# Kernel tuning notes

Hardware: AMD Instinct MI355X
Metric: run time of the kernel (lower is better)

The kernel has to match this reference:

```python
"""Hybrid macaron decoder layer (Hymba-style parallel head groups).

Per layer:
  x = x + 1/2 * SwiGLU_1(RMSNorm(x))
  h = RMSNorm(x); [A | B] = split(h @ W_in)
      A: dilated sliding-window softmax attention with ALiBi, LongNet mixture of
         (window, dilation) = (128,1), (512,4), (2048,16), merged by softmax denominators
      B: chunked gated DeltaNet with short causal conv on q/k/v, per-head decay,
         output gated RMSNorm
  x = x + W_out @ concat(A_out, B_out)
  x = x + 1/2 * SwiGLU_2(RMSNorm(x))
final RMSNorm.

Inputs: x (BATCH, SEQ, D_MODEL) float32; per-layer weights stacked on a leading DEPTH axis.
Output: (BATCH, SEQ, D_MODEL).
"""
import jax
import jax.numpy as jnp
from jax import lax
import numpy as np

D_MODEL = 1024
BATCH = 4
SEQ = 4096
DEPTH = 1

ATTN_HEADS = 8
ATTN_HEAD_DIM = 64
ATTN_WIDTH = ATTN_HEADS * ATTN_HEAD_DIM
DILATED_PATTERNS = ((128, 1), (512, 4), (2048, 16))
ATTN_BLOCK = 128
DN_HEADS = 4
DN_HEAD_DIM = 128
DN_WIDTH = DN_HEADS * DN_HEAD_DIM
DN_CHUNK = 64
CONV_WIDTH = 4
MIX_WIDTH = ATTN_WIDTH + DN_WIDTH
IN_SECTIONS = (ATTN_WIDTH, ATTN_WIDTH, ATTN_WIDTH, DN_WIDTH, DN_WIDTH, DN_WIDTH, DN_HEADS, DN_HEADS, DN_WIDTH)
IN_COLS = sum(IN_SECTIONS)
D_FF = 2816
NORM_EPS = 1e-6
L2_EPS = 1e-6
INIT_NOISE = 0.02


def rms_norm(x, gain):
    xf = x.astype(jnp.float32)
    y = xf * lax.rsqrt(jnp.mean(xf * xf, axis=-1, keepdims=True) + NORM_EPS)
    return (y * gain.astype(jnp.float32)).astype(x.dtype)


def swiglu(h, w_gate, w_up, w_down):
    return (jax.nn.silu(h @ w_gate) * (h @ w_up)) @ w_down


def alibi_slopes(n_heads):
    return jnp.asarray(np.array([2.0 ** (-8.0 * (i + 1) / n_heads) for i in range(n_heads)], dtype=np.float32))


def dilated_window_attention(q, k, v, slopes, window, dilation):
    """Causal dilated sliding window: query t attends to t - j*dilation, j = 0..window/dilation.

    q, k, v: (B, S, H, Dh) float32. Keys are gathered by stride: the sequence is split into
    `dilation` residue classes, inside each a plain banded window of window/dilation steps.
    Returns normalised output (B,S,H,Dh), row max (B,S,H), softmax denominator (B,S,H).
    """
    B, S, H, Dh = q.shape
    L = S // dilation
    W = window // dilation
    nb = -(-L // ATTN_BLOCK)
    Lp = nb * ATTN_BLOCK

    def residues(t):
        return t.reshape(B, L, dilation, H, Dh).transpose(0, 2, 3, 1, 4).reshape(B * dilation, H, L, Dh)

    qr = jnp.pad(residues(q), ((0, 0), (0, 0), (0, Lp - L), (0, 0))).reshape(B * dilation, H, nb, ATTN_BLOCK, Dh)

    def band(t):
        t = jnp.pad(residues(t), ((0, 0), (0, 0), (ATTN_BLOCK, Lp - L), (0, 0)))
        t = t.reshape(B * dilation, H, nb + 1, ATTN_BLOCK, Dh)
        return jnp.concatenate([t[:, :, :-1], t[:, :, 1:]], axis=3)

    kb, vb = band(k), band(v)
    s = jnp.einsum('zhnqd,zhnkd->zhnqk', qr, kb) * (Dh ** -0.5)
    qi = jnp.arange(ATTN_BLOCK)[:, None]
    kj = jnp.arange(2 * ATTN_BLOCK)[None, :]
    steps = qi + ATTN_BLOCK - kj
    key_idx = jnp.arange(nb)[:, None, None] * ATTN_BLOCK + kj - ATTN_BLOCK
    valid = (steps >= 0) & (steps <= W) & (key_idx >= 0)
    bias = -slopes[:, None, None, None] * (steps * dilation).astype(jnp.float32)
    s = jnp.where(valid, s + bias, -jnp.inf)
    m = jnp.max(s, axis=-1)
    p = jnp.exp(s - m[..., None])
    l = jnp.sum(p, axis=-1)
    o = jnp.einsum('zhnqk,zhnkd->zhnqd', p, vb) / l[..., None]

    def back(t):
        extra = t.shape[4:]
        t = t.reshape(B, dilation, H, Lp, *extra)[:, :, :, :L]
        perm = (0, 3, 1, 2) + tuple(range(4, 4 + len(extra)))
        return t.transpose(perm).reshape(B, S, H, *extra)

    return back(o), back(m), back(l)


def dilated_attention(q, k, v):
    """LongNet mixture of dilations: outputs weighted by their softmax denominators."""
    slopes = alibi_slopes(q.shape[2])
    outs, maxes, denoms = [], [], []
    for window, dilation in DILATED_PATTERNS:
        o, m, l = dilated_window_attention(q, k, v, slopes, window, dilation)
        outs.append(o)
        maxes.append(m)
        denoms.append(l)
    m_all = jnp.stack(maxes)
    wts = jnp.stack(denoms) * jnp.exp(m_all - jnp.max(m_all, axis=0, keepdims=True))
    return jnp.einsum('pbsh,pbshd->bshd', wts, jnp.stack(outs)) / jnp.sum(wts, axis=0)[..., None]


def gated_delta_rule(q, k, v, beta, g):
    """Chunked gated delta rule, S_t = a_t S_{t-1}(I - b_t k_t k_t^T) + b_t v_t k_t^T, o_t = S_t q_t.

    q, k: (B,S,H,Dk) unit-norm; v: (B,S,H,Dv); beta, g: (B,S,H), g = log a_t <= 0. All float32.
    """
    B, S, H, Dk = q.shape
    Dv = v.shape[-1]
    C = DN_CHUNK
    N = S // C

    def chunks(t):
        return jnp.moveaxis(t.reshape(B, N, C, H, *t.shape[3:]), 3, 1)

    q = chunks(q) * (Dk ** -0.5)
    k, v, beta = chunks(k), chunks(v), chunks(beta)
    g = jnp.cumsum(chunks(g), axis=-1)
    causal = jnp.tril(jnp.ones((C, C), dtype=bool))
    strict = jnp.tril(jnp.ones((C, C), dtype=bool), k=-1)
    decay = jnp.exp(jnp.where(causal, g[..., :, None] - g[..., None, :], -jnp.inf))
    k_beta = k * beta[..., None]
    a_mat = jnp.where(strict, jnp.einsum('bhnck,bhnjk->bhncj', k_beta, k) * decay, 0.0)
    eye = jnp.eye(C, dtype=q.dtype)
    rhs = jnp.concatenate([v * beta[..., None], k_beta * jnp.exp(g)[..., None]], axis=-1)
    sol = lax.linalg.triangular_solve(eye + a_mat, rhs, left_side=True, lower=True)
    u, w = sol[..., :Dv], sol[..., Dv:]
    attn_intra = jnp.where(causal, jnp.einsum('bhnck,bhnjk->bhncj', q, k) * decay, 0.0)

    def step(state, xs):
        q_n, k_n, u_n, w_n, g_n, a_n = xs
        v_new = u_n - jnp.einsum('bhck,bhkv->bhcv', w_n, state)
        o_n = (jnp.einsum('bhck,bhkv->bhcv', q_n * jnp.exp(g_n)[..., None], state)
               + jnp.einsum('bhcj,bhjv->bhcv', a_n, v_new))
        g_last = g_n[..., -1]
        k_dec = k_n * jnp.exp(g_last[..., None] - g_n)[..., None]
        state = state * jnp.exp(g_last)[..., None, None] + jnp.einsum('bhck,bhcv->bhkv', k_dec, v_new)
        return state, o_n

    xs = tuple(jnp.moveaxis(t, 2, 0) for t in (q, k, u, w, g, attn_intra))
    state0 = jnp.zeros((B, H, Dk, Dv), q.dtype)
    _, o = lax.scan(step, state0, xs)
    return o.transpose(1, 0, 3, 2, 4).reshape(B, S, H, Dv)


def hybrid_mixer(h, w_in, conv_w, a_log, dt_bias, dn_norm, w_out):
    """h: (B,S,D) normalised input -> (B,S,D) mixed output."""
    B, S, _ = h.shape
    f32 = jnp.float32
    split_points = np.cumsum(IN_SECTIONS)[:-1].tolist()
    aq, ak, av, dq, dk, dv, beta_raw, decay_raw, gate = jnp.split(h @ w_in, split_points, axis=-1)

    def attn_heads(t):
        return t.reshape(B, S, ATTN_HEADS, ATTN_HEAD_DIM).astype(f32)

    attn = dilated_attention(attn_heads(aq), attn_heads(ak), attn_heads(av))
    attn = attn.reshape(B, S, ATTN_WIDTH).astype(h.dtype)

    qkv = jnp.concatenate([dq, dk, dv], axis=-1)
    qkv_pad = jnp.pad(qkv, ((0, 0), (CONV_WIDTH - 1, 0), (0, 0)))
    conv = qkv_pad[:, 0:S] * conv_w[0]
    for j in range(1, CONV_WIDTH):
        conv = conv + qkv_pad[:, j:j + S] * conv_w[j]
    dq, dk, dv = jnp.split(jax.nn.silu(conv).astype(f32), 3, axis=-1)

    def dn_heads(t):
        return t.reshape(B, S, DN_HEADS, DN_HEAD_DIM)

    def l2n(t):
        return t * lax.rsqrt(jnp.sum(t * t, axis=-1, keepdims=True) + L2_EPS)

    beta = jax.nn.sigmoid(beta_raw.astype(f32))
    g = -jnp.exp(a_log.astype(f32)) * jax.nn.softplus(decay_raw.astype(f32) + dt_bias.astype(f32))
    o = gated_delta_rule(l2n(dn_heads(dq)), l2n(dn_heads(dk)), dn_heads(dv), beta, g)
    o = (o * lax.rsqrt(jnp.mean(o * o, axis=-1, keepdims=True) + NORM_EPS) * dn_norm.astype(f32)
         * jax.nn.silu(dn_heads(gate.astype(f32))))
    dn = o.reshape(B, S, DN_WIDTH).astype(h.dtype)

    return jnp.concatenate([attn, dn], axis=-1) @ w_out


def setup_inputs(seed: int = 0) -> dict:
    key = jax.random.key(seed)
    ks = jax.random.split(key, 17)
    f32 = jnp.float32
    L = DEPTH

    def normal(k, shape, scale):
        return jax.random.normal(k, shape, f32) * scale

    def gain(k, shape):
        return 1.0 + INIT_NOISE * jax.random.normal(k, shape, f32)

    dt = jnp.exp(jax.random.uniform(ks[9], (L, DN_HEADS), f32, float(np.log(1e-3)), float(np.log(1e-1))))
    return {
        "x": normal(ks[0], (BATCH, SEQ, D_MODEL), 1.0),
        "norm_ffn1": gain(ks[1], (L, D_MODEL)),
        "ffn1_gate": normal(ks[2], (L, D_MODEL, D_FF), D_MODEL ** -0.5),
        "ffn1_up": normal(ks[3], (L, D_MODEL, D_FF), D_MODEL ** -0.5),
        "ffn1_down": normal(ks[4], (L, D_FF, D_MODEL), D_FF ** -0.5),
        "norm_mix": gain(ks[5], (L, D_MODEL)),
        "w_in": normal(ks[6], (L, D_MODEL, IN_COLS), D_MODEL ** -0.5),
        "conv_w": normal(ks[7], (L, CONV_WIDTH, 3 * DN_WIDTH), CONV_WIDTH ** -0.5),
        "a_log": jnp.log(jax.random.uniform(ks[8], (L, DN_HEADS), f32, 1.0, 16.0)),
        "dt_bias": dt + jnp.log(-jnp.expm1(-dt)),
        "dn_norm": gain(ks[10], (L, DN_HEAD_DIM)),
        "w_out": normal(ks[11], (L, MIX_WIDTH, D_MODEL), MIX_WIDTH ** -0.5),
        "norm_ffn2": gain(ks[12], (L, D_MODEL)),
        "ffn2_gate": normal(ks[13], (L, D_MODEL, D_FF), D_MODEL ** -0.5),
        "ffn2_up": normal(ks[14], (L, D_MODEL, D_FF), D_MODEL ** -0.5),
        "ffn2_down": normal(ks[15], (L, D_FF, D_MODEL), D_FF ** -0.5),
        "norm_final": gain(ks[16], (D_MODEL,)),
    }


def reference(x, norm_ffn1, ffn1_gate, ffn1_up, ffn1_down, norm_mix, w_in, conv_w, a_log, dt_bias,
              dn_norm, w_out, norm_ffn2, ffn2_gate, ffn2_up, ffn2_down, norm_final):
    for i in range(DEPTH):
        x = x + 0.5 * swiglu(rms_norm(x, norm_ffn1[i]), ffn1_gate[i], ffn1_up[i], ffn1_down[i])
        x = x + hybrid_mixer(rms_norm(x, norm_mix[i]), w_in[i], conv_w[i], a_log[i], dt_bias[i],
                             dn_norm[i], w_out[i])
        x = x + 0.5 * swiglu(rms_norm(x, norm_ffn2[i]), ffn2_gate[i], ffn2_up[i], ffn2_down[i])
    return rms_norm(x, norm_final)
```

## Files before the change

### kernel.hip

```cpp
#include <hip/hip_runtime.h>
#include <hip/hip_cooperative_groups.h>
#include <cstdio>
#include <cstdint>
namespace cg = cooperative_groups;
namespace pg8 {
#define PG8_LAS __attribute__((address_space(3)))
typedef unsigned short bf16_t;
typedef short bf16x8 __attribute__((ext_vector_type(8)));
typedef float f32x4 __attribute__((ext_vector_type(4)));
typedef unsigned u32x4 __attribute__((ext_vector_type(4)));
constexpr int BM = 256, BK = 64, HALF = 128, HTB = HALF * BK * 2  , STAGE_BYTES = 8 * HTB, NXCD = 8, WGM = 8;

__host__ __device__ __forceinline__ int lds_byte(int r, int c) { const int st = (r >> 4) * 2 + (c >> 5), rr = r & 15, cc = c & 31, ob = rr * 64 + cc * 2; return st * 1024 + (ob ^ (((ob >> 9) & 1) << 5)); }
__host__ __device__ __forceinline__ void stage_rc(int b, int& R, int& C) { const int st = b / 1024, sb = b % 1024, swz = sb ^ (((sb >> 9) & 1) << 5); R = (st >> 1) * 16 + swz / 64; C = (st & 1) * 32 + (swz % 64) / 2; }
__host__ __device__ __forceinline__ int perm32(int rho) { const int n = rho >> 4, i = rho & 15; return 8 * (i >> 2) + 4 * n + (i & 3); }

struct Unit { int pm, pn; };
struct Gemm { const bf16_t* A; const bf16_t* Bt; int M, N, K; };

struct StaticOrder {
    int nM, nN, nwg, G, c;
    __host__ __device__ void init(int M, int N, int G_, int c_) { nM = M / BM; nN = N / BM; nwg = nM * nN; G = G_; c = c_; }
    __host__ __device__ bool next(int i, Unit& u) const {
        const long L = (long)i * G + c; if (L >= nwg) return false;
        int wgid = (int)L; { const int q = nwg / NXCD, r = nwg % NXCD, xcd = wgid % NXCD, off = wgid / NXCD; wgid = (xcd < r ? xcd * (q + 1) : r * (q + 1) + (xcd - r) * q) + off; }
        const int nig = WGM * nN, gid = wgid / nig, fm = gid * WGM, gsz = (nM - fm) < WGM ? (nM - fm) : WGM;
        u.pm = fm + ((wgid % nig) % gsz); u.pn = (wgid % nig) / gsz; return true;
    }
    __device__ __forceinline__ void a_ready(const Unit&) const {}
    __device__ __forceinline__ void done(const Unit&) const {}
};

__device__ __forceinline__ unsigned cvt_pk_bf16(float lo, float hi) { unsigned r; asm volatile("v_cvt_pk_bf16_f32 %0, %1, %2" : "=v"(r) : "v"(lo), "v"(hi)); return r; }
__device__ __forceinline__ float silu_f(float g) { return g * __builtin_amdgcn_rcpf(1.0f + __expf(-g)); }
struct EpiSwiGLU {
    static constexpr bool PERM = true, AFTER_DRAIN = false;
    bf16_t* O; int ldc;
    __device__ __forceinline__ void operator()(const f32x4 (&acc)[2][2][4][2], const Unit& u, int wr, int wc, int fr, int fq) const {
        const int row0 = u.pm * BM + wr * 64 + fr; const int col0 = u.pn * 128 + wc * 32 + 8 * fq;
#pragma unroll
        for (int ai = 0; ai < 2; ++ai)
#pragma unroll
            for (int m = 0; m < 4; ++m) { bf16_t* rowp = O + (size_t)(row0 + ai * HALF + m * 16) * ldc + col0;
                const f32x4 g0 = acc[ai][0][m][0], g1 = acc[ai][0][m][1], u0 = acc[ai][1][m][0], u1 = acc[ai][1][m][1];
                u32x4 w;
                w.x = cvt_pk_bf16(silu_f(g0[0]) * u0[0], silu_f(g0[1]) * u0[1]); w.y = cvt_pk_bf16(silu_f(g0[2]) * u0[2], silu_f(g0[3]) * u0[3]);
                w.z = cvt_pk_bf16(silu_f(g1[0]) * u1[0], silu_f(g1[1]) * u1[1]); w.w = cvt_pk_bf16(silu_f(g1[2]) * u1[2], silu_f(g1[3]) * u1[3]);
                *(u32x4*)rowp = w; }
    }
};
struct EpiRes {
    static constexpr bool PERM = false, AFTER_DRAIN = false;
    const float* base; float* out; int ldc; float scale;
    __device__ __forceinline__ void operator()(const f32x4 (&acc)[2][2][4][2], const Unit& u, int wr, int wc, int fr, int fq) const {
        const int row0 = u.pm * BM + wr * 64 + fr; const int col0 = u.pn * BM + wc * 32 + 4 * fq;
#pragma unroll
        for (int ai = 0; ai < 2; ++ai)
#pragma unroll
            for (int m = 0; m < 4; ++m) { const size_t off = (size_t)(row0 + ai * HALF + m * 16) * ldc + col0;
#pragma unroll
                for (int bj = 0; bj < 2; ++bj)
#pragma unroll
                    for (int n = 0; n < 2; ++n) { const f32x4 b = *(const f32x4*)(base + off + bj * HALF + n * 16); *(f32x4*)(out + off + bj * HALF + n * 16) = b + acc[ai][bj][m][n] * scale; }
                asm volatile("" ::: "memory"); }
    }
};
struct EpiProj {
    static constexpr bool PERM = true, AFTER_DRAIN = false;
    bf16_t* Qh; bf16_t* KVh; bf16_t* P2;
    __device__ __forceinline__ void operator()(const f32x4 (&acc)[2][2][4][2], const Unit& u, int wr, int wc, int fr, int fq) const {
        const int row0 = u.pm * BM + wr * 64 + fr;
#pragma unroll
        for (int ai = 0; ai < 2; ++ai)
#pragma unroll
            for (int m = 0; m < 4; ++m) { const int row = row0 + ai * HALF + m * 16, bb = row >> 12, t = row & 4095;
#pragma unroll
                for (int bj = 0; bj < 2; ++bj) { const int col = u.pn * BM + bj * HALF + wc * 32 + 8 * fq;
                    bf16_t* dst;
                    if (u.pn < 6) { const int sec = col >> 9, hc = col & 511, hh = hc >> 6, d = hc & 63; const size_t rt = (size_t)(bb * 8 + hh) * 4096 + t;
                        dst = (sec == 0) ? Qh + rt * 64 + d : KVh + rt * 128 + (sec - 1) * 64 + d; }
                    else dst = P2 + (size_t)row * 2048 + (col - 1536);
                    const f32x4 v0 = acc[ai][bj][m][0], v1 = acc[ai][bj][m][1]; u32x4 w;
                    w.x = cvt_pk_bf16(v0[0], v0[1]); w.y = cvt_pk_bf16(v0[2], v0[3]); w.z = cvt_pk_bf16(v1[0], v1[1]); w.w = cvt_pk_bf16(v1[2], v1[3]);
                    *(u32x4*)dst = w; } }
    }
};
struct EpiStoreBf16 {
    static constexpr bool PERM = true, AFTER_DRAIN = false;
    bf16_t* O; int ldc;
    __device__ __forceinline__ void operator()(const f32x4 (&acc)[2][2][4][2], const Unit& u, int wr, int wc, int fr, int fq) const {
        const int row0 = u.pm * BM + wr * 64 + fr; const int col0 = u.pn * BM + wc * 32 + 8 * fq;
#pragma unroll
        for (int ai = 0; ai < 2; ++ai)
#pragma unroll
            for (int m = 0; m < 4; ++m) { bf16_t* rowp = O + (size_t)(row0 + ai * HALF + m * 16) * ldc + col0;
#pragma unroll
                for (int bj = 0; bj < 2; ++bj) { const f32x4 v0 = acc[ai][bj][m][0], v1 = acc[ai][bj][m][1]; u32x4 w;
                    w.x = cvt_pk_bf16(v0[0], v0[1]); w.y = cvt_pk_bf16(v0[2], v0[3]); w.z = cvt_pk_bf16(v1[0], v1[1]); w.w = cvt_pk_bf16(v1[2], v1[3]);
                    *(u32x4*)(rowp + bj * HALF) = w; } }
    }
};
template <class Epi, class Sched, bool ALIGN_EPI = false, bool SP2 = false>
__device__ __forceinline__ void gemm_phase(PG8_LAS unsigned char* lds, const Gemm g, const Sched& S, const Epi& E) {
    const int tid = threadIdx.x, wid = __builtin_amdgcn_readfirstlane(tid >> 6), lane = tid & 63, wr = wid >> 2, wc = wid & 3, fr = lane & 15, fq = lane >> 4;
    const int K = g.K, nt = K / BK;
    unsigned voffA[2], voffB[2];
#pragma unroll
    for (int i = 0; i < 2; ++i) { int R, C; stage_rc(tid * 16 + i * 8192, R, C); const int Rb = Epi::PERM ? ((R & ~31) + perm32(R & 31)) : R;
        voffA[i] = (unsigned)(R * K + C) * 2u; voffB[i] = (unsigned)(Rb * K + C) * 2u; }
    const size_t kstep = (size_t)(BK * 2);
    const size_t hstep = (size_t)HALF * K * 2;
    const size_t tstep = 2 * hstep;
    const unsigned ldsw = (unsigned)wid * 1024u;
    const int aoff = lds_byte(wr * 64 + fr, fq * 8), boff = lds_byte(wc * 32 + fr, fq * 8);
#define PG8_SA(b, h) (((b) * 2 + (h)) * HTB)
// ... 72 lines not shown
            PG8_WAIT_V(6); PG8_BAR; PG8_MMA(1, 1, At, B1); PG8_BAR;
            }
        }
        if constexpr (ALIGN_EPI) { if (wr == 0) PG8_BAR; }
        if constexpr (!Epi::AFTER_DRAIN) { E(acc, cur, wr, wc, fr, fq); S.done(cur); }
        if (!has_next) break;
#pragma unroll
        for (int a = 0; a < 2; ++a)
#pragma unroll
            for (int b = 0; b < 2; ++b)
#pragma unroll
                for (int m = 0; m < 4; ++m)
#pragma unroll
                    for (int n = 0; n < 2; ++n) acc[a][b][m][n] = (f32x4){0.f, 0.f, 0.f, 0.f};
        cur = nxt; cA = nA; cB = nB; ++ui;
        if constexpr (ALIGN_EPI) { if (wr == 1) PG8_BAR; }
    }
    PG8_WAIT_V(0);
    if constexpr (!ALIGN_EPI) { if (wr == 0) PG8_BAR; }
    PG8_BAR;
    if constexpr (Epi::AFTER_DRAIN) { E.fused(acc, cur, wr, wc, fr, fq, lds, wid, lane); S.done(cur); }
#undef PG8_SA
#undef PG8_SB
#undef PG8_STAGE
#undef PG8_LDA
#undef PG8_LDB
#undef PG8_MMA
#undef PG8_WAIT_V
#undef PG8_WAIT_L
#undef PG8_BAR
#undef PG8_SCHED
}
}
constexpr int M = 16384, D = 1024, FF = 2816, NGU = 5632, NIN = 3584, SEQ = 4096;
constexpr int WIN_COLS = 3592;
constexpr size_t MiB = 1u << 20;
constexpr size_t WS_CTL = 0, CTL_BYTES = 65536;
constexpr size_t WS_WIN = 1 * MiB, WS_WOUT = 8 * MiB, WS_WGU2 = 10 * MiB, WS_WD2 = 21 * MiB;
constexpr size_t WS_XN = 27 * MiB;
constexpr size_t WS_ACT = 59 * MiB;
constexpr size_t WS_QH = 123 * MiB, WS_KVH = 139 * MiB;
constexpr int P2LD = 2048;
constexpr size_t WS_BD = 171 * MiB;
constexpr size_t WS_EG = 172 * MiB;
constexpr size_t WS_DN = 184 * MiB;
constexpr size_t WS_WGU1 = 184 * MiB, WS_WD1 = 195 * MiB;
constexpr size_t WS_QG = WS_DN, WS_KD = WS_DN + 16 * MiB, WS_U = WS_DN + 32 * MiB, WS_W = WS_DN + 48 * MiB, WS_A = WS_DN + 64 * MiB;
constexpr size_t WS_END = 256 * MiB;
constexpr int LDS_BYTES = 147456;
constexpr int NWAVES = 8;

#define GAS __attribute__((address_space(1)))
#define LAS __attribute__((address_space(3)))
typedef unsigned short bf16;
typedef unsigned v4u __attribute__((ext_vector_type(4)));
typedef unsigned v2u __attribute__((ext_vector_type(2)));
typedef float f32x4 __attribute__((ext_vector_type(4)));
typedef float f32x2 __attribute__((ext_vector_type(2)));
#define LDS_WAIT() asm volatile("s_waitcnt lgkmcnt(0)" ::: "memory")
__device__ __forceinline__ unsigned f2bf(float f) { unsigned u = __builtin_bit_cast(unsigned, f); return (u + 0x7fffu + ((u >> 16) & 1u)) >> 16; }
__device__ __forceinline__ unsigned pk2(float lo, float hi) { return f2bf(lo) | (f2bf(hi) << 16); }
__device__ __forceinline__ float bflo(unsigned u) { return __uint_as_float(u << 16); }
__device__ __forceinline__ float bfhi(unsigned u) { return __uint_as_float(u & 0xffff0000u); }
__device__ __forceinline__ float bf2f(bf16 v) { return __uint_as_float(((unsigned)v) << 16); }
__device__ __forceinline__ float wave_sum(float v) {
#pragma unroll
    for (int o = 1; o < 64; o <<= 1) v += __shfl_xor(v, o);
    return v;
}
__device__ __forceinline__ float wave_max(float v) {
#pragma unroll
    for (int o = 1; o < 64; o <<= 1) v = fmaxf(v, __shfl_xor(v, o));
    return v;
}

__device__ __forceinline__ int opq(int v) { asm volatile("" : "+v"(v)); return v; }
struct Args { const float* in[17]; float* out; unsigned char* ws; };

__device__ __forceinline__ void transpose_item(const float* src, int srcN, int srccol0, bf16* dst, int dstK, int dstrow0, int k0, LAS float* scr, int lane) {
#pragma unroll 8
    for (int i = 0; i < 32; ++i) { const int kk = 2 * i + (lane >> 5); scr[kk * 33 + (lane & 31)] = src[(size_t)(k0 + kk) * srcN + srccol0 + (lane & 31)]; }
    LDS_WAIT(); asm volatile("" ::: "memory");
    const int c = lane & 7;
#pragma unroll
    for (int j = 0; j < 4; ++j) { const int n = (lane >> 3) + 8 * j; const LAS float* s = scr + (8 * c) * 33 + n;
        v4u o; o.x = pk2(s[0 * 33], s[1 * 33]); o.y = pk2(s[2 * 33], s[3 * 33]); o.z = pk2(s[4 * 33], s[5 * 33]); o.w = pk2(s[6 * 33], s[7 * 33]);
        *(v4u*)(dst + (size_t)(dstrow0 + n) * dstK + k0 + 8 * c) = o; }
    LDS_WAIT(); asm volatile("" ::: "memory");
}
__device__ __forceinline__ void tr_gu(const float* gate, const float* up, bf16* dst, int r, LAS float* scr, int lane) {
    const int nblk = NGU / 32, kb = r / nblk, nb = r % nblk, dstrow0 = nb * 32, pn = dstrow0 >> 8, within = dstrow0 & 255;
    transpose_item(within < 128 ? gate : up, FF, pn * 128 + (within & 127), dst, D, dstrow0, kb * 64, scr, lane);
}
__device__ __forceinline__ void tr_plain(const float* src, int K, int N, bf16* dst, int r, LAS float* scr, int lane) {
    const int nblk = N / 32, kb = r / nblk, nb = r % nblk;
    transpose_item(src, N, nb * 32, dst, K, nb * 32, kb * 64, scr, lane);
}
__device__ __forceinline__ void tr_win(const float* src, bf16* dst, int r, LAS float* scr, int lane) {
    const int nblk = NIN / 32, kb = r / nblk, nb = r % nblk, dstrow0 = nb * 32;
    transpose_item(src, WIN_COLS, dstrow0 + (dstrow0 >= 3072 ? 8 : 0), dst, D, dstrow0, kb * 64, scr, lane);
}

__device__ __forceinline__ void rms_row(const float* xrow, const float* gain, int lane, f32x4 (&v)[4]) {
    const f32x4* xr = (const f32x4*)xrow + lane; const f32x4* gr = (const f32x4*)gain + lane;
    float s = 0.f;
#pragma unroll
    for (int j = 0; j < 4; ++j) { v[j] = xr[64 * j]; s += (v[j].x * v[j].x + v[j].y * v[j].y) + (v[j].z * v[j].z + v[j].w * v[j].w); }
    const float rs = 1.0f / sqrtf(wave_sum(s) * (1.f / D) + 1e-6f);
#pragma unroll
    for (int j = 0; j < 4; ++j) { const f32x4 g = gr[64 * j]; v[j] = v[j] * rs * g; }
}
__device__ __forceinline__ void store_row_bf16(bf16* orow, int lane, const f32x4 (&v)[4]) {
    v2u* o8 = (v2u*)orow + lane;
#pragma unroll
    for (int j = 0; j < 4; ++j) { v2u w; w.x = pk2(v[j].x, v[j].y); w.y = pk2(v[j].z, v[j].w); o8[64 * j] = w; }
}

__device__ __forceinline__ int kperm(int x) { return 8 * ((x & 15) >> 2) + 4 * (x >> 4) + (x & 3); }
typedef short bf16x8 __attribute__((ext_vector_type(8)));
typedef __bf16 bf16x2_t __attribute__((ext_vector_type(2)));
__device__ __forceinline__ unsigned cvtpk(float lo, float hi) { f32x2 v = {lo, hi}; bf16x2_t b = __builtin_convertvector(v, bf16x2_t); return __builtin_bit_cast(unsigned, b); }
constexpr int PQ = 0, PK = 17408, PVB = 34816, PKB = 53248, PAS = 71680, PTS = 88320, PMS = 104960, PTB = 121600, PGC = 130816;
__device__ __forceinline__ void dn_prep_item(const Args& a, LAS unsigned char* L8, int ch, int tid, int lane, int wave) {
    unsigned char* ws = a.ws;
    const bf16* PROJ = (const bf16*)(ws + WS_ACT);
    const float* BD = (const float*)(ws + WS_BD);
    const float* conv_w = a.in[7]; const float* a_log = a.in[8]; const float* dt_bias = a.in[9];
    const int bh = ch >> 6, n = ch & 63, b = bh >> 2, h = bh & 3;
    const int tok0 = b * SEQ + n * 64;
    LAS float* As = (LAS float*)(L8 + PAS); LAS float* Ts = (LAS float*)(L8 + PTS); LAS float* Ms = (LAS float*)(L8 + PMS);
    LAS float* gcs = (LAS float*)(L8 + PGC); LAS float* bts = gcs + 64;
    const int jl = lane & 15, kq = lane >> 4;
    unsigned raw[11][3];
// ... 241 lines not shown
        sc_load(R0, ws, c0, t, qtr); sc_write(R0, L8, t);
        sc_load(R1, ws, c0 + 1, t, qtr); sc_load(R2, ws, c0 + 2, t, qtr); sc_load(R0, ws, c0 + 3, t, qtr);
        SC_BARRIER();
        for (int n = 0; n < 63; n += 3) {
            sc_write(R1, L8 + ((n + 1) & 1) * SC_BUF, t);
            sc_load(R1, ws, c0 + (n + 4 < 63 ? n + 4 : 63), t, qtr);
            SC_BARRIER();
            sc_write(R2, L8 + ((n + 2) & 1) * SC_BUF, t);
            sc_load(R2, ws, c0 + (n + 5 < 63 ? n + 5 : 63), t, qtr);
            SC_BARRIER();
            sc_write(R0, L8 + ((n + 3) & 1) * SC_BUF, t);
            sc_load(R0, ws, c0 + (n + 6 < 63 ? n + 6 : 63), t, qtr);
            SC_BARRIER();
        }
        SC_BARRIER();
    } else if (wave == 6) {
        SC_BARRIER();
        for (int n = 0; n < 64; ++n) SC_BARRIER();
    } else {
        bf16* MIX = (bf16*)(ws + WS_XN);
        SC_BARRIER();
        for (int n = 0; n < 64; ++n) { if (n > 0) sc_out_tile(L8, MIX, b, h, qtr, n - 1, lane); SC_BARRIER(); }
        sc_out_tile(L8, MIX, b, h, qtr, 63, lane);
    }
    __syncthreads();
}

typedef float f32x16 __attribute__((ext_vector_type(16)));
typedef short s16x4 __attribute__((ext_vector_type(4)));
__device__ __forceinline__ s16x4 vtr(const LAS unsigned char* p) { return __builtin_bit_cast(s16x4, __builtin_amdgcn_ds_read_tr16_b64_v4i16((LAS s16x4*)p)); }
constexpr int KVP = 144;
constexpr int KV_BYTES = 384 * KVP;
constexpr size_t WS_ML = 173 * MiB;
__device__ __forceinline__ void attn_item(const bf16* Qh, const bf16* KVh, bf16* PROJ, float* ML, LAS unsigned char* L8, int item, int tid, int lane, int wave) {
    asm volatile("" : "+v"(lane));
    const int bh = item / 48, rem = item - bh * 48, p = rem >> 4, sub = rem & 15;
    const int b = bh >> 3, h = bh & 7;
    const int dsh = 2 * p, dil = 1 << dsh, nsh = 4 - dsh;
    const int r = sub >> nsh, qb = sub & ((1 << nsh) - 1);
    const int base = 256 * qb;
    const bf16* KVb = KVh + (size_t)(bh * 4096 + r) * 128;
#pragma unroll
    for (int i = 0; i < 12; ++i) { const int id = tid + 512 * i, row = id >> 4, ch = id & 15, idx = base - 128 + row;
        v4u kv = (v4u){0u, 0u, 0u, 0u};
        if (idx >= 0) kv = *(const v4u*)(KVb + (size_t)(dil * idx) * 128 + ch * 8);
        *(LAS v4u*)(L8 + ((ch & 8) ? KV_BYTES : 0) + row * KVP + (ch & 7) * 16) = kv; }
    const int ql = lane & 31, kh = lane >> 5;
    const int tq = r + dil * (base + 32 * wave + ql);
    const size_t tokq = (size_t)b * SEQ + tq;
    bf16x8 qf[4];
#pragma unroll
    for (int s = 0; s < 4; ++s) qf[s] = *(const bf16x8*)(Qh + ((size_t)bh * 4096 + tq) * 64 + 16 * s + 8 * kh);
    __syncthreads();
    f32x16 sc[5];
    {
        const LAS unsigned char* Kp = L8 + (32 * wave + ql) * KVP + kh * 16;
        bf16x8 kf[2][4];
#pragma unroll
        for (int s = 0; s < 4; ++s) kf[0][s] = *(const LAS bf16x8*)(Kp + s * 32);
#pragma unroll
        for (int kt = 0; kt < 5; ++kt) {
            if (kt + 1 < 5) {
#pragma unroll
                for (int s = 0; s < 4; ++s) kf[(kt + 1) & 1][s] = *(const LAS bf16x8*)(Kp + (kt + 1) * 32 * KVP + s * 32); }
            __builtin_amdgcn_sched_barrier(0);
            f32x16 acc = {};
// ... 131 lines not shown
    }
    __syncthreads();
}

__global__ void __launch_bounds__(NWAVES * 64, 2) fwd_megakernel(Args a) {
    extern __shared__ __attribute__((aligned(16))) unsigned char lds[];
    cg::grid_group grid = cg::this_grid();
    LAS unsigned char* L8 = (LAS unsigned char*)lds;
    LAS float* L = (LAS float*)lds;
    const int tid = threadIdx.x, lane = tid & 63, wave = __builtin_amdgcn_readfirstlane(tid >> 6);
    const int G = gridDim.x, gw = blockIdx.x * NWAVES + wave, NGW = G * NWAVES;
    unsigned char* ws = a.ws;
    unsigned* ctl = (unsigned*)(ws + WS_CTL);
    const float* x = a.in[0];
    bf16* XN = (bf16*)(ws + WS_XN); bf16* ACT = (bf16*)(ws + WS_ACT); bf16* PROJ = ACT; bf16* MIX = XN;
    bf16* Wgu1 = (bf16*)(ws + WS_WGU1); bf16* Wd1 = (bf16*)(ws + WS_WD1); bf16* Win = (bf16*)(ws + WS_WIN); bf16* Wout = (bf16*)(ws + WS_WOUT);
    bf16* Wgu2 = (bf16*)(ws + WS_WGU2); bf16* Wd2 = (bf16*)(ws + WS_WD2);
    float* out = a.out;
    volatile LAS unsigned* xbst = (volatile LAS unsigned*)(L8 + LDS_BYTES - 64);
    if (tid < 2) xbst[tid] = 0u;
    __syncthreads();
    XcdBarrier bar = xcd_barrier_post(ctl + 1024, xbst);
#define GSYNC() xcd_barrier(bar)

    {
        const int lane = opq(tid) & 63;
        LAS float* scr = L + wave * 4096;
        constexpr int I_GU = (D / 64) * (NGU / 32), I_D = (FF / 64) * (D / 32), I_IN = (D / 64) * (NIN / 32), I_O = (D / 64) * (D / 32);
        constexpr int NITEMS = 2 * I_GU + 2 * I_D + I_IN + I_O;
        for (int it = gw; it < NITEMS; it += NGW) {
            int r = it;
            if (r < I_GU) { tr_gu(a.in[2], a.in[3], Wgu1, r, scr, lane); continue; } r -= I_GU;
            if (r < I_D) { tr_plain(a.in[4], FF, D, Wd1, r, scr, lane); continue; } r -= I_D;
            if (r < I_IN) { tr_win(a.in[6], Win, r, scr, lane); continue; } r -= I_IN;
            if (r < I_O) { tr_plain(a.in[11], D, D, Wout, r, scr, lane); continue; } r -= I_O;
            if (r < I_GU) { tr_gu(a.in[13], a.in[14], Wgu2, r, scr, lane); continue; } r -= I_GU;
            tr_plain(a.in[15], FF, D, Wd2, r, scr, lane);
        }
        for (int m = gw; m < M; m += NGW) { f32x4 v[4]; rms_row(x + (size_t)m * D, a.in[1], lane, v); store_row_bf16(XN + (size_t)m * D, lane, v); }
    }
    grid.sync();
    {
        pg8::Gemm g{XN, Wgu1, M, NGU, D}; pg8::StaticOrder S; S.init(M, NGU, G, (int)blockIdx.x);
        pg8::EpiSwiGLU E{ACT, FF};
        pg8::gemm_phase<pg8::EpiSwiGLU, pg8::StaticOrder, true, true>(L8, g, S, E);
    }
    GSYNC();
    {
        pg8::Gemm g{ACT, Wd1, M, D, FF}; pg8::StaticOrder S; S.init(M, D, G, (int)blockIdx.x);
        pg8::EpiRes E{x, out, D, 0.5f};
        pg8::gemm_phase<pg8::EpiRes, pg8::StaticOrder, true, true>(L8, g, S, E);
    }
    GSYNC();
    {
        const int lane = opq(tid) & 63;
        const float* w_in = a.in[6]; float* BD = (float*)(ws + WS_BD);
        for (int m = gw; m < M; m += NGW) {
            f32x4 v[4]; rms_row(out + (size_t)m * D, a.in[5], lane, v); store_row_bf16(XN + (size_t)m * D, lane, v);
            float acc[8];
#pragma unroll
            for (int o = 0; o < 8; ++o) acc[o] = 0.f;
#pragma unroll
            for (int j = 0; j < 4; ++j)
#pragma unroll
                for (int i = 0; i < 4; ++i) { const int k = 4 * (lane + 64 * j) + i; const f32x4 w0 = *(const f32x4*)(w_in + (size_t)k * WIN_COLS + 3072), w1 = *(const f32x4*)(w_in + (size_t)k * WIN_COLS + 3076);
                    const float hv = v[j][i];
                    acc[0] += hv * w0.x; acc[1] += hv * w0.y; acc[2] += hv * w0.z; acc[3] += hv * w0.w; acc[4] += hv * w1.x; acc[5] += hv * w1.y; acc[6] += hv * w1.z; acc[7] += hv * w1.w; }
#pragma unroll
            for (int o = 0; o < 8; ++o) acc[o] = wave_sum(acc[o]);
            if (lane == 0) { *(f32x4*)(BD + (size_t)m * 8) = (f32x4){acc[0], acc[1], acc[2], acc[3]}; *(f32x4*)(BD + (size_t)m * 8 + 4) = (f32x4){acc[4], acc[5], acc[6], acc[7]}; }
        }
    }
    GSYNC();
    {
        pg8::Gemm g{XN, Win, M, NIN, D}; pg8::StaticOrder S; S.init(M, NIN, G, (int)blockIdx.x);
        pg8::EpiProj E{(bf16*)(ws + WS_QH), (bf16*)(ws + WS_KVH), PROJ};
        pg8::gemm_phase<pg8::EpiProj, pg8::StaticOrder, true, true>(L8, g, S, E);
    }
    GSYNC();
    { const int tid_ = opq(tid); for (int ch = blockIdx.x; ch < 1024; ch += G) dn_prep_item(a, L8, ch, tid_, tid_ & 63, wave); }
    GSYNC();
    {
        const int tid_ = opq(tid), lane = tid_ & 63;
        for (int it = blockIdx.x; it < 64; it += G) dn_scan_mfma(a, L8, it, tid_, lane, wave);
        float* ML = (float*)(ws + WS_ML);
        if ((int)blockIdx.x >= 64 || G <= 64) {
            const int nb = (G > 64) ? G - 64 : G, j0 = (G > 64) ? (int)blockIdx.x - 64 : (int)blockIdx.x;
            for (int item = j0; item < 1536; item += nb) attn_item((const bf16*)(ws + WS_QH), (const bf16*)(ws + WS_KVH), PROJ, ML, L8, item, tid, lane, wave);
        }
    }
    GSYNC();
    {
        const int lane = opq(tid) & 63;
        const float* dn_norm = a.in[10];
        for (int m = gw; m < M; m += NGW) {
            bf16* op = MIX + (size_t)m * 1024 + 512 + 8 * lane; const bf16* gp = PROJ + (size_t)m * P2LD + 1536 + 8 * lane;
            const v4u ow = *(const v4u*)op, gwv = *(const v4u*)gp;
            float o[8] = {bflo(ow.x), bfhi(ow.x), bflo(ow.y), bfhi(ow.y), bflo(ow.z), bfhi(ow.z), bflo(ow.w), bfhi(ow.w)};
            float gt[8] = {bflo(gwv.x), bfhi(gwv.x), bflo(gwv.y), bfhi(gwv.y), bflo(gwv.z), bfhi(gwv.z), bflo(gwv.w), bfhi(gwv.w)};
            float ss = 0.f;
#pragma unroll
            for (int i = 0; i < 8; ++i) ss += o[i] * o[i];
            ss += __shfl_xor(ss, 1); ss += __shfl_xor(ss, 2); ss += __shfl_xor(ss, 4); ss += __shfl_xor(ss, 8);
            const float rs = 1.0f / sqrtf(ss * (1.f / 128.f) + 1e-6f);
            const int d0 = (8 * lane) & 127;
            float r[8];
#pragma unroll
            for (int i = 0; i < 8; ++i) r[i] = o[i] * rs * dn_norm[d0 + i] * (gt[i] / (1.f + __expf(-gt[i])));
            v4u w; w.x = pk2(r[0], r[1]); w.y = pk2(r[2], r[3]); w.z = pk2(r[4], r[5]); w.w = pk2(r[6], r[7]);
            *(v4u*)op = w;
            {
                const int ha = lane >> 3;
                const float* ml = (const float*)(ws + WS_ML) + ((size_t)m * 8 + ha) * 6;
                const f32x2 a0 = *(const f32x2*)ml, a1 = *(const f32x2*)(ml + 2), a2 = *(const f32x2*)(ml + 4);
                const float mm = fmaxf(a0.x, fmaxf(a1.x, a2.x));
                const float w0 = a0.y * __builtin_amdgcn_exp2f(a0.x - mm), w1 = a1.y * __builtin_amdgcn_exp2f(a1.x - mm), w2 = a2.y * __builtin_amdgcn_exp2f(a2.x - mm);
                const float iw = 1.0f / (w0 + w1 + w2);
                const bf16* pp = PROJ + (size_t)m * P2LD + 8 * lane;
                const v4u p0 = *(const v4u*)pp, p1 = *(const v4u*)(pp + 512), p2 = *(const v4u*)(pp + 1024);
                float rr[8];
                rr[0] = w0 * bflo(p0.x) + w1 * bflo(p1.x) + w2 * bflo(p2.x); rr[1] = w0 * bfhi(p0.x) + w1 * bfhi(p1.x) + w2 * bfhi(p2.x);
                rr[2] = w0 * bflo(p0.y) + w1 * bflo(p1.y) + w2 * bflo(p2.y); rr[3] = w0 * bfhi(p0.y) + w1 * bfhi(p1.y) + w2 * bfhi(p2.y);
                rr[4] = w0 * bflo(p0.z) + w1 * bflo(p1.z) + w2 * bflo(p2.z); rr[5] = w0 * bfhi(p0.z) + w1 * bfhi(p1.z) + w2 * bfhi(p2.z);
                rr[6] = w0 * bflo(p0.w) + w1 * bflo(p1.w) + w2 * bflo(p2.w); rr[7] = w0 * bfhi(p0.w) + w1 * bfhi(p1.w) + w2 * bfhi(p2.w);
                v4u wa; wa.x = pk2(rr[0] * iw, rr[1] * iw); wa.y = pk2(rr[2] * iw, rr[3] * iw); wa.z = pk2(rr[4] * iw, rr[5] * iw); wa.w = pk2(rr[6] * iw, rr[7] * iw);
                *(v4u*)(MIX + (size_t)m * 1024 + 8 * lane) = wa;
            }
        }
    }
    GSYNC();
    {
        pg8::Gemm g{MIX, Wout, M, D, D}; pg8::StaticOrder S; S.init(M, D, G, (int)blockIdx.x);
        pg8::EpiRes E{out, out, D, 1.0f};
        pg8::gemm_phase<pg8::EpiRes, pg8::StaticOrder, true, true>(L8, g, S, E);
    }
    GSYNC();
    { const int ln = opq(tid) & 63; for (int m = gw; m < M; m += NGW) { f32x4 v[4]; rms_row(out + (size_t)m * D, a.in[12], ln, v); store_row_bf16(XN + (size_t)m * D, ln, v); } }
    GSYNC();
    {
        pg8::Gemm g{XN, Wgu2, M, NGU, D}; pg8::StaticOrder S; S.init(M, NGU, G, (int)blockIdx.x);
        pg8::EpiSwiGLU E{ACT, FF};
        pg8::gemm_phase<pg8::EpiSwiGLU, pg8::StaticOrder, true, true>(L8, g, S, E);
    }
    GSYNC();
    {
        pg8::Gemm g{ACT, Wd2, M, D, FF}; pg8::StaticOrder S; S.init(M, D, G, (int)blockIdx.x);
        pg8::EpiRes E{out, out, D, 0.5f};
        pg8::gemm_phase<pg8::EpiRes, pg8::StaticOrder, true, true>(L8, g, S, E);
    }
    GSYNC();
    const int lnf = opq(tid) & 63;
    for (int m = gw; m < M; m += NGW) {
        f32x4 v[4]; rms_row(out + (size_t)m * D, a.in[16], lnf, v);
        f32x4* o = (f32x4*)(out + (size_t)m * D) + lnf;
#pragma unroll
        for (int j = 0; j < 4; ++j) o[64 * j] = v[j];
    }
}

extern "C" void kernel_launch(void* const* d_in, const int* in_sizes, int n_in, void* d_out, int out_size, void* d_ws, size_t ws_size, hipStream_t stream) {
    static int grid = 0;
    if (grid == 0) {
        if (n_in != 17 || in_sizes[0] != M * D || out_size != M * D || ws_size < WS_END) { fprintf(stderr, "kernel_launch: unexpected shapes (n_in %d in0 %d out %d ws %zu)\n", n_in, n_in > 0 ? in_sizes[0] : -1, out_size, ws_size); grid = -1; return; }
        int dev = 0, cus = 0, per_cu = 0;
        hipGetDevice(&dev); hipDeviceGetAttribute(&cus, hipDeviceAttributeMultiprocessorCount, dev);
        if (hipFuncSetAttribute((const void*)fwd_megakernel, hipFuncAttributeMaxDynamicSharedMemorySize, LDS_BYTES) != hipSuccess) { fprintf(stderr, "kernel_launch: hipFuncSetAttribute failed\n"); grid = -1; return; }
        if (hipOccupancyMaxActiveBlocksPerMultiprocessor(&per_cu, (const void*)fwd_megakernel, NWAVES * 64, LDS_BYTES) != hipSuccess || per_cu < 1) { fprintf(stderr, "kernel_launch: occupancy query says %d blocks/CU\n", per_cu); (void)hipGetLastError(); per_cu = 1; }
        grid = cus * 1;
        fprintf(stderr, "kernel_launch: cus %d per_cu %d grid %d\n", cus, per_cu, grid);
    }
    if (grid < 0) return;
    hipMemsetAsync((char*)d_ws + WS_CTL, 0, CTL_BYTES, stream);
    Args a{};
    for (int i = 0; i < 17; ++i) a.in[i] = (const float*)d_in[i];
    a.out = (float*)d_out; a.ws = (unsigned char*)d_ws;
    void* args[] = {&a};
    hipError_t e = hipLaunchCooperativeKernel((const void*)fwd_megakernel, dim3(grid), dim3(NWAVES * 64), args, LDS_BYTES, stream);
    if (e != hipSuccess) fprintf(stderr, "cooperative launch failed: %s (grid %d)\n", hipGetErrorString(e), grid);
}
```

Measured before the change: 1.118 ms.

## Fold RMSNorm into GEMM epilogues and weights, removing standalone norm phases

```diff
diff --git a/kernel.hip b/kernel.hip
--- a/kernel.hip
+++ b/kernel.hip
@@ -33,54 +33,74 @@
 
 __device__ __forceinline__ unsigned cvt_pk_bf16(float lo, float hi) { unsigned r; asm volatile("v_cvt_pk_bf16_f32 %0, %1, %2" : "=v"(r) : "v"(lo), "v"(hi)); return r; }
 __device__ __forceinline__ float silu_f(float g) { return g * __builtin_amdgcn_rcpf(1.0f + __expf(-g)); }
-struct EpiSwiGLU {
+__device__ __forceinline__ float row_rs(const float* SS, int row) {
+    const f32x4* sp = (const f32x4*)(SS + (size_t)row * 16); const f32x4 a = sp[0], b = sp[1], c = sp[2], d = sp[3];
+    const float s = ((a[0] + a[1]) + (a[2] + a[3])) + ((b[0] + b[1]) + (b[2] + b[3])) + ((c[0] + c[1]) + (c[2] + c[3])) + ((d[0] + d[1]) + (d[2] + d[3]));
+    return 1.0f / sqrtf(s * (1.0f / 1024.0f) + 1e-6f);
+}
+template <bool RS> struct EpiSwiGLU {
     static constexpr bool PERM = true, AFTER_DRAIN = false;
-    bf16_t* O; int ldc;
+    bf16_t* O; int ldc; const float* SS;
     __device__ __forceinline__ void operator()(const f32x4 (&acc)[2][2][4][2], const Unit& u, int wr, int wc, int fr, int fq) const {
         const int row0 = u.pm * BM + wr * 64 + fr; const int col0 = u.pn * 128 + wc * 32 + 8 * fq;
 #pragma unroll
         for (int ai = 0; ai < 2; ++ai)
 #pragma unroll
-            for (int m = 0; m < 4; ++m) { bf16_t* rowp = O + (size_t)(row0 + ai * HALF + m * 16) * ldc + col0;
-                const f32x4 g0 = acc[ai][0][m][0], g1 = acc[ai][0][m][1], u0 = acc[ai][1][m][0], u1 = acc[ai][1][m][1];
+            for (int m = 0; m < 4; ++m) { const int row = row0 + ai * HALF + m * 16; bf16_t* rowp = O + (size_t)row * ldc + col0;
+                const float rs = RS ? row_rs(SS, row) : 1.0f;
+                const f32x4 g0 = acc[ai][0][m][0] * rs, g1 = acc[ai][0][m][1] * rs, u0 = acc[ai][1][m][0] * rs, u1 = acc[ai][1][m][1] * rs;
                 u32x4 w;
                 w.x = cvt_pk_bf16(silu_f(g0[0]) * u0[0], silu_f(g0[1]) * u0[1]); w.y = cvt_pk_bf16(silu_f(g0[2]) * u0[2], silu_f(g0[3]) * u0[3]);
                 w.z = cvt_pk_bf16(silu_f(g1[0]) * u1[0], silu_f(g1[1]) * u1[1]); w.w = cvt_pk_bf16(silu_f(g1[2]) * u1[2], silu_f(g1[3]) * u1[3]);
                 *(u32x4*)rowp = w; }
     }
 };
-struct EpiRes {
+template <bool XB> struct EpiRes {
     static constexpr bool PERM = false, AFTER_DRAIN = false;
-    const float* base; float* out; int ldc; float scale;
+    const float* base; float* out; int ldc; float scale; bf16_t* xb; float* SS;
     __device__ __forceinline__ void operator()(const f32x4 (&acc)[2][2][4][2], const Unit& u, int wr, int wc, int fr, int fq) const {
         const int row0 = u.pm * BM + wr * 64 + fr; const int col0 = u.pn * BM + wc * 32 + 4 * fq;
 #pragma unroll
         for (int ai = 0; ai < 2; ++ai)
 #pragma unroll
-            for (int m = 0; m < 4; ++m) { const size_t off = (size_t)(row0 + ai * HALF + m * 16) * ldc + col0;
+            for (int m = 0; m < 4; ++m) { const int row = row0 + ai * HALF + m * 16; const size_t off = (size_t)row * ldc + col0; float ss = 0.f;
 #pragma unroll
                 for (int bj = 0; bj < 2; ++bj)
 #pragma unroll
-                    for (int n = 0; n < 2; ++n) { const f32x4 b = *(const f32x4*)(base + off + bj * HALF + n * 16); *(f32x4*)(out + off + bj * HALF + n * 16) = b + acc[ai][bj][m][n] * scale; }
+                    for (int n = 0; n < 2; ++n) { const f32x4 b = *(const f32x4*)(base + off + bj * HALF + n * 16); const f32x4 v = b + acc[ai][bj][m][n] * scale; *(f32x4*)(out + off + bj * HALF + n * 16) = v;
+                        if (XB) { ss += (v[0] * v[0] + v[1] * v[1]) + (v[2] * v[2] + v[3] * v[3]);
+                            unsigned lo = cvt_pk_bf16(v[0], v[1]), hi = cvt_pk_bf16(v[2], v[3]); unsigned long long pk = ((unsigned long long)hi << 32) | lo;
+                            *(unsigned long long*)(xb + off + bj * HALF + n * 16) = pk; } }
+                if (XB) { ss += __shfl_xor(ss, 16); ss += __shfl_xor(ss, 32); if (fq == 0) SS[(size_t)row * 16 + u.pn * 4 + wc] = ss; }
                 asm volatile("" ::: "memory"); }
     }
 };
 struct EpiProj {
     static constexpr bool PERM = true, AFTER_DRAIN = false;
-    bf16_t* Qh; bf16_t* KVh; bf16_t* P2;
+    bf16_t* Qh; bf16_t* KVh; bf16_t* P2; float* BD; const float* SS;
     __device__ __forceinline__ void operator()(const f32x4 (&acc)[2][2][4][2], const Unit& u, int wr, int wc, int fr, int fq) const {
         const int row0 = u.pm * BM + wr * 64 + fr;
+        if (u.pn == 14) {
+            if (wc == 0 && fq == 0) {
+#pragma unroll
+                for (int ai = 0; ai < 2; ++ai)
+#pragma unroll
+                    for (int m = 0; m < 4; ++m) { const int row = row0 + ai * HALF + m * 16; const float rs = row_rs(SS, row);
+                        *(f32x4*)(BD + (size_t)row * 8) = acc[ai][0][m][0] * rs; *(f32x4*)(BD + (size_t)row * 8 + 4) = acc[ai][0][m][1] * rs; }
+            }
+            return;
+        }
 #pragma unroll
         for (int ai = 0; ai < 2; ++ai)
 #pragma unroll
-            for (int m = 0; m < 4; ++m) { const int row = row0 + ai * HALF + m * 16, bb = row >> 12, t = row & 4095;
+            for (int m = 0; m < 4; ++m) { const int row = row0 + ai * HALF + m * 16, bb = row >> 12, t = row & 4095; const float rs = row_rs(SS, row);
 #pragma unroll
                 for (int bj = 0; bj < 2; ++bj) { const int col = u.pn * BM + bj * HALF + wc * 32 + 8 * fq;
                     bf16_t* dst;
                     if (u.pn < 6) { const int sec = col >> 9, hc = col & 511, hh = hc >> 6, d = hc & 63; const size_t rt = (size_t)(bb * 8 + hh) * 4096 + t;
                         dst = (sec == 0) ? Qh + rt * 64 + d : KVh + rt * 128 + (sec - 1) * 64 + d; }
                     else dst = P2 + (size_t)row * 2048 + (col - 1536);
-                    const f32x4 v0 = acc[ai][bj][m][0], v1 = acc[ai][bj][m][1]; u32x4 w;
+                    const f32x4 v0 = acc[ai][bj][m][0] * rs, v1 = acc[ai][bj][m][1] * rs; u32x4 w;
                     w.x = cvt_pk_bf16(v0[0], v0[1]); w.y = cvt_pk_bf16(v0[2], v0[3]); w.z = cvt_pk_bf16(v1[0], v1[1]); w.w = cvt_pk_bf16(v1[2], v1[3]);
                     *(u32x4*)dst = w; } }
     }
@@ -219,11 +239,11 @@
 #undef PG8_SCHED
 }
 }
-constexpr int M = 16384, D = 1024, FF = 2816, NGU = 5632, NIN = 3584, SEQ = 4096;
+constexpr int M = 16384, D = 1024, FF = 2816, NGU = 5632, NIN = 3840, SEQ = 4096;
 constexpr int WIN_COLS = 3592;
 constexpr size_t MiB = 1u << 20;
 constexpr size_t WS_CTL = 0, CTL_BYTES = 65536;
-constexpr size_t WS_WIN = 1 * MiB, WS_WOUT = 8 * MiB, WS_WGU2 = 10 * MiB, WS_WD2 = 21 * MiB;
+constexpr size_t WS_WIN = MiB / 4, WS_WOUT = 8 * MiB, WS_WGU2 = 10 * MiB, WS_WD2 = 21 * MiB;
 constexpr size_t WS_XN = 27 * MiB;
 constexpr size_t WS_ACT = 59 * MiB;
 constexpr size_t WS_QH = 123 * MiB, WS_KVH = 139 * MiB;
@@ -264,9 +284,9 @@
 __device__ __forceinline__ int opq(int v) { asm volatile("" : "+v"(v)); return v; }
 struct Args { const float* in[17]; float* out; unsigned char* ws; };
 
-__device__ __forceinline__ void transpose_item(const float* src, int srcN, int srccol0, bf16* dst, int dstK, int dstrow0, int k0, LAS float* scr, int lane) {
+__device__ __forceinline__ void transpose_item(const float* src, int srcN, int srccol0, bf16* dst, int dstK, int dstrow0, int k0, LAS float* scr, int lane, const float* gain = nullptr, int nvalid = 32) {
 #pragma unroll 8
-    for (int i = 0; i < 32; ++i) { const int kk = 2 * i + (lane >> 5); scr[kk * 33 + (lane & 31)] = src[(size_t)(k0 + kk) * srcN + srccol0 + (lane & 31)]; }
+    for (int i = 0; i < 32; ++i) { const int kk = 2 * i + (lane >> 5); float v = ((lane & 31) < nvalid) ? src[(size_t)(k0 + kk) * srcN + srccol0 + (lane & 31)] : 0.f; if (gain) v *= gain[k0 + kk]; scr[kk * 33 + (lane & 31)] = v; }
     LDS_WAIT(); asm volatile("" ::: "memory");
     const int c = lane & 7;
 #pragma unroll
@@ -275,17 +295,18 @@
         *(v4u*)(dst + (size_t)(dstrow0 + n) * dstK + k0 + 8 * c) = o; }
     LDS_WAIT(); asm volatile("" ::: "memory");
 }
-__device__ __forceinline__ void tr_gu(const float* gate, const float* up, bf16* dst, int r, LAS float* scr, int lane) {
+__device__ __forceinline__ void tr_gu(const float* gate, const float* up, bf16* dst, int r, LAS float* scr, int lane, const float* gain = nullptr) {
     const int nblk = NGU / 32, kb = r / nblk, nb = r % nblk, dstrow0 = nb * 32, pn = dstrow0 >> 8, within = dstrow0 & 255;
-    transpose_item(within < 128 ? gate : up, FF, pn * 128 + (within & 127), dst, D, dstrow0, kb * 64, scr, lane);
+    transpose_item(within < 128 ? gate : up, FF, pn * 128 + (within & 127), dst, D, dstrow0, kb * 64, scr, lane, gain);
 }
 __device__ __forceinline__ void tr_plain(const float* src, int K, int N, bf16* dst, int r, LAS float* scr, int lane) {
     const int nblk = N / 32, kb = r / nblk, nb = r % nblk;
     transpose_item(src, N, nb * 32, dst, K, nb * 32, kb * 64, scr, lane);
 }
-__device__ __forceinline__ void tr_win(const float* src, bf16* dst, int r, LAS float* scr, int lane) {
+__device__ __forceinline__ void tr_win(const float* src, bf16* dst, int r, LAS float* scr, int lane, const float* gain) {
     const int nblk = NIN / 32, kb = r / nblk, nb = r % nblk, dstrow0 = nb * 32;
-    transpose_item(src, WIN_COLS, dstrow0 + (dstrow0 >= 3072 ? 8 : 0), dst, D, dstrow0, kb * 64, scr, lane);
+    const int srccol0 = dstrow0 < 3072 ? dstrow0 : (dstrow0 < 3584 ? dstrow0 + 8 : 3072), nvalid = dstrow0 < 3584 ? 32 : (dstrow0 == 3584 ? 8 : 0);
+    transpose_item(src, WIN_COLS, srccol0, dst, D, dstrow0, kb * 64, scr, lane, gain, nvalid);
 }
 
 __device__ __forceinline__ void rms_row(const float* xrow, const float* gain, int lane, f32x4 (&v)[4]) {
@@ -593,6 +614,8 @@
 constexpr int KVP = 144;
 constexpr int KV_BYTES = 384 * KVP;
 constexpr size_t WS_ML = 173 * MiB;
+constexpr size_t WS_SS = 176 * MiB;
+constexpr size_t WS_XNB2 = 184 * MiB;
 __device__ __forceinline__ void attn_item(const bf16* Qh, const bf16* KVh, bf16* PROJ, float* ML, LAS unsigned char* L8, int item, int tid, int lane, int wave) {
     asm volatile("" : "+v"(lane));
     const int bh = item / 48, rem = item - bh * 48, p = rem >> 4, sub = rem & 15;
@@ -790,9 +813,9 @@
             int r = it;
             if (r < I_GU) { tr_gu(a.in[2], a.in[3], Wgu1, r, scr, lane); continue; } r -= I_GU;
             if (r < I_D) { tr_plain(a.in[4], FF, D, Wd1, r, scr, lane); continue; } r -= I_D;
-            if (r < I_IN) { tr_win(a.in[6], Win, r, scr, lane); continue; } r -= I_IN;
+            if (r < I_IN) { tr_win(a.in[6], Win, r, scr, lane, a.in[5]); continue; } r -= I_IN;
             if (r < I_O) { tr_plain(a.in[11], D, D, Wout, r, scr, lane); continue; } r -= I_O;
-            if (r < I_GU) { tr_gu(a.in[13], a.in[14], Wgu2, r, scr, lane); continue; } r -= I_GU;
+            if (r < I_GU) { tr_gu(a.in[13], a.in[14], Wgu2, r, scr, lane, a.in[12]); continue; } r -= I_GU;
             tr_plain(a.in[15], FF, D, Wd2, r, scr, lane);
         }
         for (int m = gw; m < M; m += NGW) { f32x4 v[4]; rms_row(x + (size_t)m * D, a.in[1], lane, v); store_row_bf16(XN + (size_t)m * D, lane, v); }
@@ -800,39 +823,19 @@
     grid.sync();
     {
         pg8::Gemm g{XN, Wgu1, M, NGU, D}; pg8::StaticOrder S; S.init(M, NGU, G, (int)blockIdx.x);
-        pg8::EpiSwiGLU E{ACT, FF};
-        pg8::gemm_phase<pg8::EpiSwiGLU, pg8::StaticOrder, true, true>(L8, g, S, E);
+        pg8::EpiSwiGLU<false> E{ACT, FF, nullptr};
+        pg8::gemm_phase<pg8::EpiSwiGLU<false>, pg8::StaticOrder, true, true>(L8, g, S, E);
     }
     GSYNC();
     {
         pg8::Gemm g{ACT, Wd1, M, D, FF}; pg8::StaticOrder S; S.init(M, D, G, (int)blockIdx.x);
-        pg8::EpiRes E{x, out, D, 0.5f};
-        pg8::gemm_phase<pg8::EpiRes, pg8::StaticOrder, true, true>(L8, g, S, E);
+        pg8::EpiRes<true> E{x, out, D, 0.5f, XN, (float*)(ws + WS_SS)};
+        pg8::gemm_phase<pg8::EpiRes<true>, pg8::StaticOrder, true, true>(L8, g, S, E);
     }
     GSYNC();
     {
-        const int lane = opq(tid) & 63;
-        const float* w_in = a.in[6]; float* BD = (float*)(ws + WS_BD);
-        for (int m = gw; m < M; m += NGW) {
-            f32x4 v[4]; rms_row(out + (size_t)m * D, a.in[5], lane, v); store_row_bf16(XN + (size_t)m * D, lane, v);
-            float acc[8];
-#pragma unroll
-            for (int o = 0; o < 8; ++o) acc[o] = 0.f;
-#pragma unroll
-            for (int j = 0; j < 4; ++j)
-#pragma unroll
-                for (int i = 0; i < 4; ++i) { const int k = 4 * (lane + 64 * j) + i; const f32x4 w0 = *(const f32x4*)(w_in + (size_t)k * WIN_COLS + 3072), w1 = *(const f32x4*)(w_in + (size_t)k * WIN_COLS + 3076);
-                    const float hv = v[j][i];
-                    acc[0] += hv * w0.x; acc[1] += hv * w0.y; acc[2] += hv * w0.z; acc[3] += hv * w0.w; acc[4] += hv * w1.x; acc[5] += hv * w1.y; acc[6] += hv * w1.z; acc[7] += hv * w1.w; }
-#pragma unroll
-            for (int o = 0; o < 8; ++o) acc[o] = wave_sum(acc[o]);
-            if (lane == 0) { *(f32x4*)(BD + (size_t)m * 8) = (f32x4){acc[0], acc[1], acc[2], acc[3]}; *(f32x4*)(BD + (size_t)m * 8 + 4) = (f32x4){acc[4], acc[5], acc[6], acc[7]}; }
-        }
-    }
-    GSYNC();
-    {
         pg8::Gemm g{XN, Win, M, NIN, D}; pg8::StaticOrder S; S.init(M, NIN, G, (int)blockIdx.x);
-        pg8::EpiProj E{(bf16*)(ws + WS_QH), (bf16*)(ws + WS_KVH), PROJ};
+        pg8::EpiProj E{(bf16*)(ws + WS_QH), (bf16*)(ws + WS_KVH), PROJ, (float*)(ws + WS_BD), (const float*)(ws + WS_SS)};
         pg8::gemm_phase<pg8::EpiProj, pg8::StaticOrder, true, true>(L8, g, S, E);
     }
     GSYNC();
@@ -889,22 +892,20 @@
     GSYNC();
     {
         pg8::Gemm g{MIX, Wout, M, D, D}; pg8::StaticOrder S; S.init(M, D, G, (int)blockIdx.x);
-        pg8::EpiRes E{out, out, D, 1.0f};
-        pg8::gemm_phase<pg8::EpiRes, pg8::StaticOrder, true, true>(L8, g, S, E);
+        pg8::EpiRes<true> E{out, out, D, 1.0f, (bf16*)(ws + WS_XNB2), (float*)(ws + WS_SS)};
+        pg8::gemm_phase<pg8::EpiRes<true>, pg8::StaticOrder, true, true>(L8, g, S, E);
     }
     GSYNC();
-    { const int ln = opq(tid) & 63; for (int m = gw; m < M; m += NGW) { f32x4 v[4]; rms_row(out + (size_t)m * D, a.in[12], ln, v); store_row_bf16(XN + (size_t)m * D, ln, v); } }
+    {
+        pg8::Gemm g{(const bf16*)(ws + WS_XNB2), Wgu2, M, NGU, D}; pg8::StaticOrder S; S.init(M, NGU, G, (int)blockIdx.x);
+        pg8::EpiSwiGLU<true> E{ACT, FF, (const float*)(ws + WS_SS)};
+        pg8::gemm_phase<pg8::EpiSwiGLU<true>, pg8::StaticOrder, true, true>(L8, g, S, E);
+    }
     GSYNC();
     {
-        pg8::Gemm g{XN, Wgu2, M, NGU, D}; pg8::StaticOrder S; S.init(M, NGU, G, (int)blockIdx.x);
-        pg8::EpiSwiGLU E{ACT, FF};
-        pg8::gemm_phase<pg8::EpiSwiGLU, pg8::StaticOrder, true, true>(L8, g, S, E);
-    }
-    GSYNC();
-    {
         pg8::Gemm g{ACT, Wd2, M, D, FF}; pg8::StaticOrder S; S.init(M, D, G, (int)blockIdx.x);
-        pg8::EpiRes E{out, out, D, 0.5f};
-        pg8::gemm_phase<pg8::EpiRes, pg8::StaticOrder, true, true>(L8, g, S, E);
+        pg8::EpiRes<false> E{out, out, D, 0.5f, nullptr, nullptr};
+        pg8::gemm_phase<pg8::EpiRes<false>, pg8::StaticOrder, true, true>(L8, g, S, E);
     }
     GSYNC();
     const int lnf = opq(tid) & 63;
```

Result: faster. 1.087 ms (-2.8%).
